# Optimization experiments

Measured on AMD Instinct MI355X. Metric: run time of the kernel, lower is better.

Reference implementation:

```python
import math
import jax
import jax.numpy as jnp
from jax import lax
import numpy as np

D_MODEL = 1024
BATCH = 4
SEQ = 4096
DEPTH = 4

GRID_W = 64
CTX_LEN = 256
EPS = 1e-6
N_BRANCH = 3
BRANCH_W = D_MODEL // 2
N_MOD = 9
D_FF = ((8 * D_MODEL // 3 + 255) // 256) * 256
CONV_W = 4
CONV_LEFT = 2
ML_HEADS = 4
ML_DV = BRANCH_W // ML_HEADS
ML_DK = ML_DV // 2
ML_QK = ML_HEADS * ML_DK
ML_V = BRANCH_W
ML_CHUNK = 64
LRU_WIDTH = BRANCH_W
LRU_BLOCKS = 8
LRU_BLOCK = LRU_WIDTH // LRU_BLOCKS
LRU_C = 8.0
DN_HEADS = 4
DN_DV = BRANCH_W // DN_HEADS
DN_DK = DN_DV
DN_K = DN_HEADS * DN_DK
DN_V = BRANCH_W
DN_CHUNK = 64
IN_WIDTHS = (ML_QK, ML_QK, ML_V, ML_V, 4 * ML_HEADS,
             LRU_WIDTH, LRU_WIDTH,
             DN_K, DN_K, DN_V, DN_V, 4 * DN_HEADS,
             N_BRANCH * D_MODEL)
D_IN = sum(IN_WIDTHS)


def rmsnorm(x, g):
    x32 = x.astype(jnp.float32)
    y = x32 * lax.rsqrt(jnp.mean(x32 * x32, axis=-1, keepdims=True) + EPS)
    return (y * g.astype(jnp.float32)).astype(x.dtype)


def l2norm(x):
    x32 = x.astype(jnp.float32)
    return (x32 * lax.rsqrt(jnp.sum(x32 * x32, axis=-1, keepdims=True) + EPS)).astype(x.dtype)


def modulate(x, g, shift, scale):
    return rmsnorm(x, g) * (1 + scale) + shift


def centred_conv(x, w):
    L = x.shape[1]
    xp = jnp.pad(x, ((0, 0), (CONV_LEFT, CONV_W - 1 - CONV_LEFT), (0, 0)))
    return sum(xp[:, j:j + L] * w[j] for j in range(CONV_W))


def to_chunks(a, T):
    B, L = a.shape[:2]
    return jnp.moveaxis(a.reshape((B, L // T, T) + a.shape[2:]), 1, 0)


def from_chunks(a):
    nc, B, T = a.shape[:3]
    return jnp.moveaxis(a, 0, 1).reshape((B, nc * T) + a.shape[3:])


def to_colmajor(a):
    B, S = a.shape[:2]
    rows = S // GRID_W
    a = a.reshape((B, rows, GRID_W) + a.shape[2:])
    return jnp.swapaxes(a, 1, 2).reshape((B, S) + a.shape[3:])


def from_colmajor(a):
    B, S = a.shape[:2]
    rows = S // GRID_W
    a = a.reshape((B, GRID_W, rows) + a.shape[2:])
    return jnp.swapaxes(a, 1, 2).reshape((B, S) + a.shape[3:])


def bidir_prefix(scan_fn, ctx_f, ctx_b, lat_f, lat_b, init):
    flip = lambda t: tuple(jnp.flip(a, axis=1) for a in t)
    st_f, yc_f = scan_fn(ctx_f, init)
    _, yl_f = scan_fn(lat_f, st_f)
    st_b, yc_b = scan_fn(flip(ctx_b), init)
    _, yl_b = scan_fn(flip(lat_b), st_b)
    return yc_f + jnp.flip(yc_b, axis=1), yl_f + jnp.flip(yl_b, axis=1)


def mlstm_scan(inp, state):
    dtype = inp[0].dtype
    q, k, v, ig, fg = (a.astype(jnp.float32) for a in inp)
    T = ML_CHUNK
    causal = jnp.tril(jnp.ones((T, T), dtype=bool))

    def step(carry, blk):
        C, n, m = carry
        qc, kc, vc, ic, fc = blk
        b = jnp.cumsum(jax.nn.log_sigmoid(fc), axis=1)
        logD = b[:, :, None, :] - b[:, None, :, :] + ic[:, None, :, :]
        logD = jnp.where(causal[None, :, :, None], logD, -jnp.inf)
        inter = b + m[:, None, :]
        m_t = jnp.maximum(inter, jnp.max(logD, axis=2))
        w_in = jnp.exp(inter - m_t)
        s = jnp.einsum('bthd,bshd->btsh', qc, kc) * jnp.exp(logD - m_t[:, :, None, :])
        num = jnp.einsum('btsh,bshv->bthv', s, vc) + w_in[..., None] * jnp.einsum('bthd,bhdv->bthv', qc, C)
        den = jnp.sum(s, axis=2) + w_in * jnp.einsum('bthd,bhd->bth', qc, n)
        h = num / jnp.maximum(jnp.abs(den), jnp.exp(-m_t))[..., None]
        bT = b[:, -1]
        log_ws = bT[:, None, :] - b + ic
        m_new = jnp.maximum(bT + m, jnp.max(log_ws, axis=1))
        ws = jnp.exp(log_ws - m_new[:, None, :])
        dec = jnp.exp(bT + m - m_new)
        C = dec[..., None, None] * C + jnp.einsum('bth,bthd,bthv->bhdv', ws, kc, vc)
        n = dec[..., None] * n + jnp.einsum('bth,bthd->bhd', ws, kc)
        return (C, n, m_new), h

    state, h = lax.scan(step, state, tuple(to_chunks(a, T) for a in (q, k, v, ig, fg)))
    return state, from_chunks(h).astype(dtype)


def _mlstm_prep(q, k, v, gt, gate_b):
    B, L, _ = q.shape
    q = q.reshape(B, L, ML_HEADS, ML_DK) * (ML_DK ** -0.5)
    k = k.reshape(B, L, ML_HEADS, ML_DK)
    v = v.reshape(B, L, ML_HEADS, ML_DV)
    gt = gt.reshape(B, L, 4, ML_HEADS) + gate_b
    return (q, k, v, gt[:, :, 0], gt[:, :, 2]), (q, k, v, gt[:, :, 1], gt[:, :, 3])


def _mlstm_out(h, o, norm_g):
    B, L = h.shape[:2]
    h = rmsnorm(h, norm_g.reshape(ML_HEADS, ML_DV)).reshape(B, L, ML_V)
    return h * jax.nn.sigmoid(o)


def mlstm_branch(pc, pl, gate_b, norm_g, with_ctx_out):
    fc, bc = _mlstm_prep(pc[0], pc[1], pc[2], pc[4], gate_b)
    fl, bl = _mlstm_prep(pl[0], pl[1], pl[2], pl[4], gate_b)
    B = pl[0].shape[0]
    init = (jnp.zeros((B, ML_HEADS, ML_DK, ML_DV), jnp.float32),
            jnp.zeros((B, ML_HEADS, ML_DK), jnp.float32),
            jnp.zeros((B, ML_HEADS), jnp.float32))
    hc, hl = bidir_prefix(mlstm_scan, fc, bc, fl, bl, init)
    yc = _mlstm_out(hc, pc[3], norm_g) if with_ctx_out else None
    return yc, _mlstm_out(hl, pl[3], norm_g)


def blockdiag(x, w):
    B, L, C = x.shape
    return jnp.einsum('blni,nij->blnj', x.reshape(B, L, LRU_BLOCKS, LRU_BLOCK), w).reshape(B, L, C)


def lru_scan(inp, h0):
    dtype = inp[1].dtype
    log_a, bx = (a.astype(jnp.float32) for a in inp)
    a = jnp.exp(log_a)
    bx = bx.at[:, 0].add(a[:, 0] * h0)
    comb = lambda l, r: (l[0] * r[0], r[0] * l[1] + r[1])
    _, h = lax.associative_scan(comb, (a, bx), axis=1)
    return h[:, -1], h.astype(dtype)


def _lru_prep(xb, conv_w, conv_b, w_a, b_a, w_x, b_x, lam):
    xc = centred_conv(xb, conv_w) + conv_b

    def direction(d):
        r = jax.nn.sigmoid(blockdiag(xc, w_a[d]) + b_a[d])
        i = jax.nn.sigmoid(blockdiag(xc, w_x[d]) + b_x[d])
        log_a = -LRU_C * jax.nn.softplus(-lam[d]) * r
        return (log_a, jnp.sqrt(-jnp.expm1(2 * log_a)) * (i * xc))

    return direction(0), direction(1)


def lru_branch(pc, pl, conv_w, conv_b, w_a, b_a, w_x, b_x, lam, with_ctx_out):
    fc, bc = _lru_prep(pc[0], conv_w, conv_b, w_a, b_a, w_x, b_x, lam)
    fl, bl = _lru_prep(pl[0], conv_w, conv_b, w_a, b_a, w_x, b_x, lam)
    init = jnp.zeros((pl[0].shape[0], LRU_WIDTH), jnp.float32)
    hc, hl = bidir_prefix(lru_scan, fc, bc, fl, bl, init)
    yc = hc * jax.nn.gelu(pc[1]) if with_ctx_out else None
    return yc, hl * jax.nn.gelu(pl[1])


def gdn_scan(inp, S0):
    dtype = inp[0].dtype
    q, k, v, g, beta = (a.astype(jnp.float32) for a in inp)
    T = DN_CHUNK
    incl = jnp.tril(jnp.ones((T, T), dtype=bool))
    strict = jnp.tril(jnp.ones((T, T), dtype=bool), -1)
    eye = jnp.eye(T, dtype=jnp.float32)

    def step(S, blk):
        qc, kc, vc, gc, bc = blk
        qc, kc, vc = (jnp.swapaxes(a, 1, 2) for a in (qc, kc, vc))
        gc, bc = jnp.swapaxes(gc, 1, 2), jnp.swapaxes(bc, 1, 2)
        G = jnp.cumsum(gc, axis=-1)
        diff = G[..., :, None] - G[..., None, :]
        gam = jnp.where(incl, jnp.exp(jnp.where(incl, diff, 0.0)), 0.0)
        A = jnp.where(strict, bc[..., :, None] * jnp.einsum('bhtd,bhsd->bhts', kc, kc) * gam, 0.0)
        rhs = jnp.concatenate([bc[..., None] * vc, bc[..., None] * kc * jnp.exp(G)[..., None]], axis=-1)
        sol = lax.linalg.triangular_solve(eye + A, rhs, left_side=True, lower=True, unit_diagonal=True)
        u, w = sol[..., :DN_DV], sol[..., DN_DV:]
        vnew = u - jnp.einsum('bhtk,bhkv->bhtv', w, S)
        o = (jnp.exp(G)[..., None] * jnp.einsum('bhtk,bhkv->bhtv', qc, S)
             + jnp.einsum('bhts,bhsv->bhtv', jnp.einsum('bhtk,bhsk->bhts', qc, kc) * gam, vnew))
        GT = G[..., -1]
        S = (jnp.exp(GT)[..., None, None] * S
             + jnp.einsum('bhs,bhsk,bhsv->bhkv', jnp.exp(GT[..., None] - G), kc, vnew))
        return S, jnp.swapaxes(o, 1, 2)

    S, o = lax.scan(step, S0, tuple(to_chunks(a, T) for a in (q, k, v, g, beta)))
    return S, from_chunks(o).astype(dtype)


def _gdn_prep(q, k, v, ba, conv_w, a_log, dt_bias):
    B, L, _ = q.shape
    qkv = jax.nn.silu(centred_conv(jnp.concatenate([q, k, v], axis=-1), conv_w))
    q, k, v = jnp.split(qkv, [DN_K, 2 * DN_K], axis=-1)
    q = l2norm(q.reshape(B, L, DN_HEADS, DN_DK)) * (DN_DK ** -0.5)
    k = l2norm(k.reshape(B, L, DN_HEADS, DN_DK))
    v = v.reshape(B, L, DN_HEADS, DN_DV)
    ba = ba.reshape(B, L, 4, DN_HEADS).astype(jnp.float32)
    beta = jax.nn.sigmoid(ba[:, :, 0:2])
    g = -jnp.exp(a_log.astype(jnp.float32)) * jax.nn.softplus(ba[:, :, 2:4] + dt_bias.astype(jnp.float32))
    return (q, k, v, g[:, :, 0], beta[:, :, 0]), (q, k, v, g[:, :, 1], beta[:, :, 1])


def _gdn_out(o, z, norm_g):
    B, L = o.shape[:2]
    z = z.reshape(B, L, DN_HEADS, DN_DV)
    return (rmsnorm(o, norm_g) * jax.nn.silu(z)).reshape(B, L, DN_V)


def dn_branch(pc, pl, conv_w, a_log, dt_bias, norm_g, with_ctx_out):
    fc, bc = _gdn_prep(pc[0], pc[1], pc[2], pc[4], conv_w, a_log, dt_bias)
    fl, bl = _gdn_prep(to_colmajor(pl[0]), to_colmajor(pl[1]), to_colmajor(pl[2]), to_colmajor(pl[4]),
# ... rest of the reference not shown
```

## Files before the change

### kernel.hip

```cpp
#include <hip/hip_runtime.h>
#include <hip/hip_cooperative_groups.h>
#include <cstdio>
namespace cg = cooperative_groups;

#define LAS __attribute__((address_space(3)))
#define DEVI __device__ __forceinline__
typedef unsigned short bf16_t;
typedef short bf16x8 __attribute__((ext_vector_type(8)));
typedef float f32x4 __attribute__((ext_vector_type(4)));
typedef float f32x2 __attribute__((ext_vector_type(2)));
typedef unsigned u32x4 __attribute__((ext_vector_type(4)));
typedef unsigned u32x2 __attribute__((ext_vector_type(2)));

constexpr int D = 1024, NBATCH = 4, SEQ = 4096, CTXL = 256, DEPTH = 4, DFF = 2816, DINP = 7936;
constexpr int MLAT = NBATCH * SEQ, MTOT = MLAT + NBATCH * CTXL;
constexpr int NCH = 68;
constexpr int C_MLQ = 0, C_MLK = 256, C_MLV = 512, C_MLO = 1024, C_MLG = 1536, C_LRX = 1552, C_LRY = 2064,
              C_DNQ = 2576, C_DNZ = 4112, C_DNBA = 4624, C_GATE = 4640, C_END = 7712;
constexpr float EPS = 1e-6f;

constexpr size_t SZ_WGU = (size_t)2 * DFF * D * 2, SZ_WDN = (size_t)D * DFF * 2;
constexpr size_t WS_MOD = 16384;
constexpr size_t WS_WGU = 1u << 20;
constexpr size_t WS_WDN = WS_WGU + 2 * SZ_WGU;
// ... 833 lines not shown
            const int mt = wid;
#pragma unroll
            for (int nt = 0; nt < 4; ++nt) {
                const u32x2 ur = ur4[nt];
                f32x4 a = (f32x4){0.f, 0.f, 0.f, 0.f};
#pragma unroll
                for (int kk = 0; kk < 4; ++kk) a = MFMA16(ldfrag(sST, 136, mt * 16, kk * 32, lane), ldfrag(sW, 136, nt * 16, kk * 32, lane), a);
                const int t = nt * 16 + fr, e0 = mt * 16 + fq * 4;
                sVN[(e0 + 0) * 72 + t] = (bf16_t)f2bf(__uint_as_float(ur[0] << 16) - a[0]); sVN[(e0 + 1) * 72 + t] = (bf16_t)f2bf(__uint_as_float(ur[0] & 0xffff0000u) - a[1]);
                sVN[(e0 + 2) * 72 + t] = (bf16_t)f2bf(__uint_as_float(ur[1] << 16) - a[2]); sVN[(e0 + 3) * 72 + t] = (bf16_t)f2bf(__uint_as_float(ur[1] & 0xffff0000u) - a[3]);
            }
#pragma unroll
            for (int ti = 0; ti < 2; ++ti) {
                const int tile = wid * 2 + ti, m2 = tile >> 2, n2 = tile & 3;
                f32x4 a = (f32x4){0.f, 0.f, 0.f, 0.f};
#pragma unroll
                for (int kk = 0; kk < 4; ++kk) a = MFMA16(ldfrag(sQ, 136, m2 * 16, kk * 32, lane), ldfrag(sK, 136, n2 * 16, kk * 32, lane), a);
                const int s = n2 * 16 + fr;
#pragma unroll
                for (int jj = 0; jj < 4; ++jj) { const int t = m2 * 16 + fq * 4 + jj; sA2[t * 72 + s] = (bf16_t)f2bf(s <= t ? a[jj] * __expf(sc[t] - sc[s]) : 0.f); }
            }
        }
        lbar();
        {
            const int nt = wid;
#pragma unroll
            for (int mt = 0; mt < 4; ++mt) {
                f32x4 a = (f32x4){0.f, 0.f, 0.f, 0.f};
#pragma unroll
                for (int kk = 0; kk < 4; ++kk) a = MFMA16(ldfrag(sQ, 136, mt * 16, kk * 32, lane), ldfrag(sST, 136, nt * 16, kk * 32, lane), a);
#pragma unroll
                for (int jj = 0; jj < 4; ++jj) a[jj] *= sc[128 + mt * 16 + fq * 4 + jj];
#pragma unroll
                for (int kk = 0; kk < 2; ++kk) a = MFMA16(ldfrag(sA2, 72, mt * 16, kk * 32, lane), ldfrag(sVN, 72, nt * 16, kk * 32, lane), a);
                const int e = nt * 16 + fr;
#pragma unroll
                for (int jj = 0; jj < 4; ++jj) { const int t = mt * 16 + fq * 4 + jj; const int i = dir ? 63 - t : t; if (dir) sO[i * 132 + e] += a[jj]; else sO[i * 132 + e] = a[jj]; }
            }
        }
        lbar();
    }
    {
        const PW p{opq64(pw0.ws)};
        unsigned char* shm = opq(shm_in);
        const int tid = MYTID;
        const int j = item % NCH, h = (item / NCH) & 3, b = item / (NCH * 4);
        bf16_t* P = (bf16_t*)(p.ws + WS_P);
        float* sO = (float*)(shm + 114688);
    {
        const int i = tid >> 3, e0 = (tid & 7) * 16;
        float v[16], ss = 0.f;
#pragma unroll
        for (int e = 0; e < 16; ++e) { v[e] = sO[i * 132 + e0 + e]; ss += v[e] * v[e]; }
        ss += __shfl_xor(ss, 1, 64); ss += __shfl_xor(ss, 2, 64); ss += __shfl_xor(ss, 4, 64);
        const float rs = rsqrtf(ss * (1.f / 128.f) + EPS);
        const int row = tok_row(true, 0, b, j, i);
        bf16_t* zp = P + (size_t)row * DINP + C_DNZ + h * 128 + e0;
        const float* g = pin(22) + l * 128 + e0;
#pragma unroll
        for (int half = 0; half < 2; ++half) {
            float z[8]; unpack8(*(const u32x4*)(zp + half * 8), z); float o[8];
#pragma unroll
            for (int e = 0; e < 8; ++e) o[e] = v[half * 8 + e] * rs * g[half * 8 + e] * z[e];
            bf16_t* zd = dry ? (bf16_t*)(p.ws + WS_GB) + (size_t)row * 512 + h * 128 + e0 : zp;
            *(u32x4*)(zd + half * 8) = pack8(o);
        }
    }
    lbar();
    }
    item = nitem;
    }
}

DEVI float ml_gates(const PW& p, const bf16_t* P, int l, int b, int c, int h, int dir, float* sc, int lane) {
    const int row = tok_row(false, dir, b, c, lane);
    const float ig = bf2f(P[(size_t)row * DINP + C_MLG + dir * 4 + h]) + pin(10)[l * 16 + dir * 4 + h];
    const float fg = bf2f(P[(size_t)row * DINP + C_MLG + (2 + dir) * 4 + h]) + pin(10)[l * 16 + (2 + dir) * 4 + h];
    float bb = logsig(fg);
#pragma unroll
    for (int o = 1; o < 64; o <<= 1) { const float t = __shfl_up(bb, o, 64); if (lane >= o) bb += t; }
    sc[lane] = bb; sc[64 + lane] = ig;
    return __shfl(bb, 63, 64);
}
DEVI void ml_prep_item(const PW& pw0, int l, int item, unsigned char* shm_in, int wv) {
    const PW p{opq64(pw0.ws)};
    unsigned char* shm = opq(shm_in);
    const int tid = MYTID, wid = __builtin_amdgcn_readfirstlane(tid >> 6), lane = tid & 63, fr = lane & 15, fq = lane >> 4;
    const int c = item % NCH, h = (item / NCH) & 3, b = (item / (NCH * 4)) & 3, dir = item / (NCH * 16);
    const bf16_t* P = (const bf16_t*)(p.ws + WS_P);
    bf16_t* sKT = (bf16_t*)shm;
    bf16_t* sVT = (bf16_t*)(shm + 9216);
    float* sc = (float*)(shm + 27648);
    const float* gp = (const float*)(p.ws + WS_GATES) + (size_t)(2176 + item) * 320;
    if (tid < 64) sc[128 + tid] = gp[128 + tid];
    {
        const int t = tid >> 3, cg8 = (tid & 7) * 8; const int row = tok_row(false, dir, b, c, t);
        float x[8]; unpack8(*(const u32x4*)(P + (size_t)row * DINP + C_MLK + h * 64 + cg8), x);
#pragma unroll
        for (int e = 0; e < 8; ++e) sKT[tix(cg8 + e, t)] = (bf16_t)f2bf(x[e]);
    }
#pragma unroll
    for (int r = 0; r < 2; ++r) {
        const int idx = tid + 512 * r, t = idx >> 4, cg8 = (idx & 15) * 8; const int row = tok_row(false, dir, b, c, t);
        float x[8]; unpack8(*(const u32x4*)(P + (size_t)row * DINP + C_MLV + h * 128 + cg8), x); const float w = gp[128 + t];
#pragma unroll
        for (int e = 0; e < 8; ++e) sVT[tix(cg8 + e, t)] = (bf16_t)f2bf(x[e] * w);
    }
    lbar();
    float* KV = (float*)(p.ws + WS_Y) + (size_t)item * 8192;
    {
        const int nt = wid;
#pragma unroll
        for (int mt = 0; mt < 4; ++mt) {
            f32x4 a = (f32x4){0.f, 0.f, 0.f, 0.f};
#pragma unroll
            for (int kk = 0; kk < 2; ++kk) a = MFMA16(ldfragT(sKT, mt * 16, kk * 32, lane), ldfragT(sVT, nt * 16, kk * 32, lane), a);
            *(f32x4*)(KV + (nt * 16 + fr) * 64 + mt * 16 + fq * 4) = a;
        }
    }
    if (tid < 64) { float s = 0.f;
        for (int t = 0; t < 64; ++t) s += sc[128 + t] * bf2f(sKT[tix(tid, t)]);
        ((float*)(p.ws + WS_SM + SM_MN))[item * 64 + tid] = s; }
    lbar();
}
DEVI void ml_seq(const PW& pw0, int gtid, int nthreads) {
    const PW p{opq64(pw0.ws)};
    const float* MSC = (const float*)(p.ws + WS_SM + SM_MSC);
    float* MM = (float*)(p.ws + WS_SM + SM_MM);
    for (int g = gtid; g < 32 * 4096 + 32 * 32; g += nthreads) {
        const bool isn = g >= 32 * 4096; const int gg = isn ? g - 32 * 4096 : g;
        const int chain = isn ? gg >> 5 : gg >> 12, e2 = isn ? gg & 31 : gg & 4095;
        float* base = isn ? (float*)(p.ws + WS_SM + SM_MN) + (size_t)chain * NCH * 64 + e2 * 2 : (float*)(p.ws + WS_Y) + (size_t)chain * NCH * 8192 + e2 * 2;
        const int stride = isn ? 64 : 8192;
        float m = 0.f; f32x2 C = (f32x2){0.f, 0.f};
        for (int c0 = 0; c0 < NCH; c0 += 17) {
            f32x2 kv[17]; f32x2 sc[17];
#pragma unroll
            for (int u = 0; u < 17; ++u) { kv[u] = *(const f32x2*)(base + (size_t)(c0 + u) * stride); sc[u] = *(const f32x2*)(MSC + (chain * NCH + c0 + u) * 2); }
#pragma unroll
            for (int u = 0; u < 17; ++u) {
                *(f32x2*)(base + (size_t)(c0 + u) * stride) = C;
                if (!isn && e2 == 0) MM[chain * NCH + c0 + u] = m;
                const float mn = fmaxf(sc[u][0] + m, sc[u][1]);
                const float a = __expf(sc[u][0] + m - mn), s = __expf(sc[u][1] - mn);
                C = C * a + kv[u] * s; m = mn;
            }
        }
    }
}
DEVI void ml_out_item(const PW& pw0, int l, int item, unsigned char* shm_in, int wv, int dry = 0) {
    const PW p{opq64(pw0.ws)};
    unsigned char* shm = opq(shm_in);
    const int tid = MYTID, wid = __builtin_amdgcn_readfirstlane(tid >> 6), lane = tid & 63, fr = lane & 15, fq = lane >> 4;
    const int j = item % NCH, h = (item / NCH) & 3, b = item / (NCH * 4);
    bf16_t* P = (bf16_t*)(p.ws + WS_P);
    bf16_t* sQ = (bf16_t*)shm;
    bf16_t* sK = (bf16_t*)(shm + 9216);
    bf16_t* sVT = (bf16_t*)(shm + 18432);
    bf16_t* sCT = (bf16_t*)(shm + 36864);
    bf16_t* sS = (bf16_t*)(shm + 55296);
    float* sO = (float*)(shm + 64512);
    float* sc = (float*)(shm + 98304);
#pragma unroll 1
    for (int dir = 0; dir < 2; ++dir) {
        const int c = dir_chunk(dir, j);
        const int it2 = ((dir * 4 + b) * 4 + h) * NCH + c;
        if (wid == 0) {
            const float* gp = (const float*)(p.ws + WS_GATES) + (size_t)(2176 + it2) * 320;
            const float m = ((const float*)(p.ws + WS_SM + SM_MM))[it2];
            const float bb = gp[lane], pm = gp[192 + lane];
            sc[lane] = bb; sc[64 + lane] = gp[64 + lane];
            const float mt = bb + fmaxf(m, pm);
            sc[128 + lane] = mt; sc[192 + lane] = __expf(bb + m - mt);
            sc[320 + lane] = ((const float*)(p.ws + WS_SM + SM_MN))[it2 * 64 + lane];
        }
        {
            const int t = tid >> 3, cg8 = (tid & 7) * 8; const int row = tok_row(false, dir, b, c, t);
            float x[8]; unpack8(*(const u32x4*)(P + (size_t)row * DINP + C_MLQ + h * 64 + cg8), x);
#pragma unroll
            for (int e = 0; e < 8; ++e) x[e] *= 0.125f;
            *(u32x4*)(sQ + t * 72 + cg8) = pack8(x);
            *(u32x4*)(sK + t * 72 + cg8) = *(const u32x4*)(P + (size_t)row * DINP + C_MLK + h * 64 + cg8);
        }
#pragma unroll
        for (int r = 0; r < 2; ++r) {
            const int idx = tid + 512 * r, t = idx >> 4, cg8 = (idx & 15) * 8; const int row = tok_row(false, dir, b, c, t);
            float x[8]; unpack8(*(const u32x4*)(P + (size_t)row * DINP + C_MLV + h * 128 + cg8), x);
#pragma unroll
            for (int e = 0; e < 8; ++e) sVT[tix(cg8 + e, t)] = (bf16_t)f2bf(x[e]);
        }
        {
            const float* CT = (const float*)(p.ws + WS_Y) + (size_t)it2 * 8192;
#pragma unroll
            for (int r = 0; r < 4; ++r) { const int idx = tid + 512 * r, e = idx >> 4, d4 = (idx & 15) * 4; const f32x4 v = *(const f32x4*)(CT + e * 64 + d4);
                u32x2 w; w[0] = pk2(v[0], v[1]); w[1] = pk2(v[2], v[3]); *(u32x2*)(sCT + e * 72 + d4) = w; }
        }
        lbar();
#pragma unroll
        for (int ti = 0; ti < 2; ++ti) {
            const int tile = wid * 2 + ti, m2 = tile >> 2, n2 = tile & 3;
            f32x4 a = (f32x4){0.f, 0.f, 0.f, 0.f};
#pragma unroll
            for (int kk = 0; kk < 2; ++kk) a = MFMA16(ldfrag(sQ, 72, m2 * 16, kk * 32, lane), ldfrag(sK, 72, n2 * 16, kk * 32, lane), a);
            const int s = n2 * 16 + fr;
#pragma unroll
            for (int jj = 0; jj < 4; ++jj) { const int t = m2 * 16 + fq * 4 + jj;
                sS[t * 72 + s] = (bf16_t)f2bf(s <= t ? a[jj] * __expf(sc[t] - sc[s] + sc[64 + s] - sc[128 + t]) : 0.f); }
        }
        lbar();
        if (tid < 64) {
            float ds = 0.f, qn = 0.f;
            for (int s = 0; s < 64; ++s) { ds += bf2f(sS[tid * 72 + s]); qn += bf2f(sQ[tid * 72 + s]) * sc[320 + s]; }
            const float den = ds + sc[192 + tid] * qn;
            sc[256 + tid] = 1.f / fmaxf(fabsf(den), __expf(-sc[128 + tid]));
        }
        lbar();
        {
            const int nt = wid;
#pragma unroll
            for (int mt = 0; mt < 4; ++mt) {
                f32x4 a = (f32x4){0.f, 0.f, 0.f, 0.f};
#pragma unroll
                for (int kk = 0; kk < 2; ++kk) a = MFMA16(ldfrag(sQ, 72, mt * 16, kk * 32, lane), ldfrag(sCT, 72, nt * 16, kk * 32, lane), a);
#pragma unroll
                for (int jj = 0; jj < 4; ++jj) a[jj] *= sc[192 + mt * 16 + fq * 4 + jj];
#pragma unroll
                for (int kk = 0; kk < 2; ++kk) a = MFMA16(ldfrag(sS, 72, mt * 16, kk * 32, lane), ldfragT(sVT, nt * 16, kk * 32, lane), a);
                const int e = nt * 16 + fr;
#pragma unroll
                for (int jj = 0; jj < 4; ++jj) { const int t = mt * 16 + fq * 4 + jj; const int i = dir ? 63 - t : t; const float hv = a[jj] * sc[256 + t];
                    if (dir) sO[i * 132 + e] += hv; else sO[i * 132 + e] = hv; }
            }
        }
        lbar();
    }
    {
        const int i = tid >> 3, e0 = (tid & 7) * 16;
        float v[16], ss = 0.f;
#pragma unroll
        for (int e = 0; e < 16; ++e) { v[e] = sO[i * 132 + e0 + e]; ss += v[e] * v[e]; }
        ss += __shfl_xor(ss, 1, 64); ss += __shfl_xor(ss, 2, 64); ss += __shfl_xor(ss, 4, 64);
        const float rs = rsqrtf(ss * (1.f / 128.f) + EPS);
        const int row = tok_row(false, 0, b, j, i);
        bf16_t* op = P + (size_t)row * DINP + C_MLO + h * 128 + e0;
        const float* g = pin(11) + l * 512 + h * 128 + e0;
#pragma unroll
        for (int half = 0; half < 2; ++half) {
            float z[8]; unpack8(*(const u32x4*)(op + half * 8), z); float o[8];
#pragma unroll
            for (int e = 0; e < 8; ++e) o[e] = v[half * 8 + e] * rs * g[half * 8 + e] * z[e];
            bf16_t* od = dry ? (bf16_t*)(p.ws + WS_GB) + (size_t)row * 512 + h * 128 + e0 : op;
            *(u32x4*)(od + half * 8) = pack8(o);
        }
    }
    lbar();
}

DEVI void lru_item(const PW& pw0, int l, int item, int mode, unsigned char* shm_in, int wv, int dry = 0) {
    const PW p{opq64(pw0.ws)};
    unsigned char* shm = opq(shm_in);
    const int tid = MYTID, wid = __builtin_amdgcn_readfirstlane(tid >> 6), lane = tid & 63, fr = lane & 15, fq = lane >> 4;
    const int n4 = item & 3, j = (item >> 2) % NCH, b = (item >> 2) / NCH; const bool isctx = j < 4;
    bf16_t* P = (bf16_t*)(p.ws + WS_P);
    bf16_t* sX = (bf16_t*)shm;
    const int p0 = (isctx ? j : j - 4) * 64;
    const float* cw = pin(12) + (size_t)l * 4 * 512; const float* cb = pin(13) + (size_t)l * 512;
    {
        const int ch = lane * 8, i0 = wid * 8;
        f32x4 w[4][2];
#pragma unroll
        for (int jj = 0; jj < 4; ++jj) { w[jj][0] = *(const f32x4*)(cw + jj * 512 + ch); w[jj][1] = *(const f32x4*)(cw + jj * 512 + ch + 4); }
        const f32x4 b0 = *(const f32x4*)(cb + ch), b1 = *(const f32x4*)(cb + ch + 4);
        u32x4 raw[11];
#pragma unroll
        for (int r = 0; r < 11; ++r) { const int row = pos_row(false, b, isctx, p0 + i0 + r - 2);
            raw[r] = (u32x4){0u, 0u, 0u, 0u}; if (row >= 0) raw[r] = *(const u32x4*)(P + (size_t)row * DINP + C_LRX + ch); }
#pragma unroll
        for (int i = 0; i < 8; ++i) {
            float a[8] = {b0[0], b0[1], b0[2], b0[3], b1[0], b1[1], b1[2], b1[3]};
#pragma unroll
            for (int jj = 0; jj < 4; ++jj) { float x[8]; unpack8(raw[i + jj], x);
#pragma unroll
                for (int e = 0; e < 4; ++e) { a[e] += w[jj][0][e] * x[e]; a[4 + e] += w[jj][1][e] * x[4 + e]; } }
            *(u32x4*)(sX + (i0 + i) * 520 + ch) = pack8(a);
        }
    }
    lbar();
    const int blk = wid;
    const bf16_t* WL = (const bf16_t*)(p.ws + WS_WLRU);
    float* LAGG = (float*)(p.ws + WS_SM + SM_LAGG);
    {
        const int ch = blk * 64 + n4 * 16 + fr;
        float hsum[4][4];
#pragma unroll
        for (int mt = 0; mt < 4; ++mt)
#pragma unroll
            for (int jj = 0; jj < 4; ++jj) hsum[mt][jj] = 0.f;
#pragma unroll
        for (int dir = 0; dir < 2; ++dir) {
            const bf16_t* wa = WL + (size_t)(0 * 16 + dir * 8 + blk) * 4096 + (n4 * 16 + fr) * 64 + fq * 8;
            const bf16_t* wx = WL + (size_t)(1 * 16 + dir * 8 + blk) * 4096 + (n4 * 16 + fr) * 64 + fq * 8;
            bf16x8 ba[2], bx[2];
#pragma unroll
            for (int kk = 0; kk < 2; ++kk) { ba[kk] = *(const bf16x8*)(wa + kk * 32); bx[kk] = *(const bf16x8*)(wx + kk * 32); }
            const int c = dir_chunk(dir, j);
            const size_t aidx = (((size_t)dir * 4 + b) * NCH + c) * 512 + ch;
            const float hin0 = mode ? LAGG[aidx * 2] : 0.f;
            const float bias_a = pin(15)[(size_t)l * 1024 + dir * 512 + ch], bias_x = pin(17)[(size_t)l * 1024 + dir * 512 + ch];
            const float cl = -8.f * softplus(-pin(18)[(size_t)l * 1024 + dir * 512 + ch]);
            float av[4][4], bv[4][4];
#pragma unroll
            for (int mt = 0; mt < 4; ++mt) {
                f32x4 aa = (f32x4){0.f, 0.f, 0.f, 0.f}, ax = aa;
#pragma unroll
                for (int kk = 0; kk < 2; ++kk) { const bf16x8 af = ldfrag(sX, 520, mt * 16, blk * 64 + kk * 32, lane); aa = MFMA16(af, ba[kk], aa); ax = MFMA16(af, bx[kk], ax); }
#pragma unroll
                for (int jj = 0; jj < 4; ++jj) {
                    const int t = mt * 16 + fq * 4 + jj;
                    const float rr = sigm(aa[jj] + bias_a), ii = sigm(ax[jj] + bias_x), la = cl * rr;
                    const float ea = __expf(la);
                    av[mt][jj] = ea;
                    bv[mt][jj] = __builtin_amdgcn_sqrtf(fmaxf(1.f - ea * ea, 0.f)) * ii * bf2f(sX[t * 520 + ch]);
                }
            }
            float hin = hin0;
            float Pc = 1.f, Hc = 0.f;
#pragma unroll
            for (int mi = 0; mi < 4; ++mi) {
                const int mt = dir ? 3 - mi : mi;
                float Pl = 1.f, Hl = 0.f;
#pragma unroll
                for (int ji = 0; ji < 4; ++ji) { const int jj = dir ? 3 - ji : ji; Pl = av[mt][jj] * Pl; Hl = av[mt][jj] * Hl + bv[mt][jj]; }
                float Pq[4], Hq[4];
#pragma unroll
                for (int q = 0; q < 4; ++q) { Pq[q] = __shfl(Pl, fr + 16 * q, 64); Hq[q] = __shfl(Hl, fr + 16 * q, 64); }
                if (mode == 0) {
#pragma unroll
                    for (int qi = 0; qi < 4; ++qi) { const int q = dir ? 3 - qi : qi; Hc = Pq[q] * Hc + Hq[q]; Pc = Pq[q] * Pc; }
// ... 82 lines not shown
#define XB_SPIN(cond, bar) do { unsigned _sp = 0; while (cond) { __builtin_amdgcn_s_sleep(1); \
    if ((++_sp & 255u) == 0u) { if (xb_ld(&(bar)[XB_TMO])) break; if (_sp > XB_SPIN_CAP) { atomicAdd(&(bar)[XB_TMO], 1u); break; } } } } while (0)
DEVI void xcd_barrier_complete(unsigned* bar, unsigned x, unsigned G, unsigned& nloc, unsigned& nx) {
    unsigned sum, cnt, mine, sp = 0u;
    for (;;) {
        sum = 0u; cnt = 0u; mine = 0u;
#pragma unroll
        for (unsigned j = 0; j < 16; ++j) { const unsigned c = xb_ld(&bar[XB_XCNT(j)]); sum += c; cnt += (c > 0u) ? 1u : 0u; mine = (j == x) ? c : mine; }
        if (sum == G) break;
        __builtin_amdgcn_s_sleep(1);
        if ((++sp & 255u) == 0u) { if (xb_ld(&bar[XB_TMO])) break; if (sp > XB_SPIN_CAP) { atomicAdd(&bar[XB_TMO], 1u); break; } }
    }
    nloc = mine > 0u ? mine : 1u; nx = cnt > 0u ? cnt : 1u;
}
DEVI void gsync(unsigned* bar, volatile LAS unsigned* st, int G, int wv) {
    asm volatile("s_waitcnt vmcnt(0)" ::: "memory");
    __syncthreads();
    const int ln = (int)__builtin_amdgcn_mbcnt_hi(~0u, __builtin_amdgcn_mbcnt_lo(~0u, 0u));
    if (wv == 0 && ln == 0) {
        __builtin_amdgcn_s_waitcnt(0);
        const unsigned x = xb_xcc_id();
        unsigned nloc = st[0], nx = st[1];
        if (nloc == 0u) { xcd_barrier_complete(bar, x, (unsigned)G, nloc, nx); st[0] = nloc; st[1] = nx; }
        const unsigned old = xb_add(&bar[XB_XSUB(x)], 1u);
        const unsigned gen = old / nloc;
        if (old + 1u == (gen + 1u) * nloc) {
            __builtin_amdgcn_fence(__ATOMIC_RELEASE, "agent");
            asm volatile("s_waitcnt vmcnt(0)" ::: "memory");
            const unsigned og = xb_add(&bar[XB_TOP], 1u);
            const unsigned tg = og / nx;
            if (og + 1u == (tg + 1u) * nx) xb_add(&bar[XB_TOPGEN], 1u);
            else XB_SPIN(xb_ld(&bar[XB_TOPGEN]) == tg, bar);
            __builtin_amdgcn_fence(__ATOMIC_ACQUIRE, "agent");
            xb_add(&bar[XB_XGEN(x)], 1u);
            asm volatile("s_waitcnt vmcnt(0)" ::: "memory");
        } else {
            XB_SPIN(xb_ld(&bar[XB_XGEN(x)]) == gen, bar);
            __builtin_amdgcn_fence(__ATOMIC_ACQUIRE, "agent");
            asm volatile("s_waitcnt vmcnt(0)" ::: "memory");
        }
    }
    __syncthreads();
}

__global__ void __launch_bounds__(512) mega(Params p) {
    extern __shared__ __attribute__((aligned(16))) unsigned char shm[];
    cg::grid_group grid = cg::this_grid();
    const int wv = __builtin_amdgcn_readfirstlane(threadIdx.x >> 6);
    const int G = gridDim.x, nwaves = G * 8, nthreads = G * 512;
#define TIDS const int tid = MYTID, wid = tid >> 6, lane = tid & 63, gwave = blockIdx.x * 8 + wid, gtid = blockIdx.x * 512 + tid; (void)gtid; (void)gwave; (void)lane;
    LAS unsigned char* lds = (LAS unsigned char*)shm;
#define WSQ unsigned char* ws = opq64(pw.ws); bf16_t* Hb = (bf16_t*)(ws + WS_H); bf16_t* Pb = (bf16_t*)(ws + WS_P); float* Yb = (float*)(ws + WS_Y); (void)Hb; (void)Pb; (void)Yb;

    const PW pw{p.ws};
    unsigned* bar = (unsigned*)p.ws;
    volatile LAS unsigned* xst = (volatile LAS unsigned*)((LAS unsigned char*)shm + (LDS_BYTES - 16));
    if (threadIdx.x == 0) { xst[0] = 0u; xst[1] = 0u; (void)xb_add(&bar[XB_XCNT(xb_xcc_id())], 1u); }
    __syncthreads();
    for (int rep = 0; rep < REP_CVT; ++rep) {
    mod_phase(pw, shm, wv);
    { TIDS convert_phase(pw, 0, shm, gwave, nwaves, wid, lane); }
    }
    grid.sync();
    { TIDS rowwise_phase(pw, 0, MTOT, 0, 0, 0.f, 0, 0, 0, 0, 0, gwave, nwaves, lane); }
    gsync(bar, xst, G, wv);

#pragma unroll 1
    for (int l = 0; l < DEPTH; ++l) {
        const bool last = l == DEPTH - 1;
#pragma unroll 1
        for (int f = 0; f < 2; ++f) {
            if (f == 1) {
                { WSQ pg8::Gemm g{Hb, (const bf16_t*)(ws + WS_WIN), 68, 31, D, D, 1, 0, 0, 0, 0, D, 0}; pg8::Order S; S.init(68, 31, 1, G, blockIdx.x);
                  pg8::EpiInProj E{Pb, DINP}; for (int rep = 0; rep < REP_GEMM; ++rep) pg8::gemm_phase(lds, g, S, E, wv); }
                gsync(bar, xst, G, wv);
                { TIDS gate_phase(pw, l, gwave, nwaves, lane); }
                gsync(bar, xst, G, wv);
#pragma unroll 1
                for (int rep2 = 0; rep2 < REP_PREPSEQ; ++rep2) {
#pragma unroll 1
                for (int rep = 0; rep < REP_PREP; ++rep)
                {
                    gdn_prep_all(pw, l, blockIdx.x, G, shm, wv);
                    for (int it = (blockIdx.x + G / 2) % G; it < 2176; it += G) for (int r3 = 0; r3 < REP_MLP; ++r3) ml_prep_item(pw, l, it, shm, wv);
                    for (int it = (blockIdx.x + G / 4) % G; it < 1088; it += G) for (int r3 = 0; r3 < REP_LRU0; ++r3) lru_item(pw, l, it, 0, shm, wv);
                }
                gsync(bar, xst, G, wv);
                for (int u = blockIdx.x; u < 256; u += G) gdn_seq_unit(pw, u, shm, wv);
                { TIDS ml_seq(pw, gtid, nthreads); }
                { TIDS lru_seq(pw, gtid, nthreads); }
                gsync(bar, xst, G, wv);
                }
                gdn_out_all(pw, l, blockIdx.x, G, last, shm, wv);
                for (int it = (blockIdx.x + G / 4) % G; it < 1088; it += G) { if (last && (it % NCH) < 4) continue; if (DRY_MO) ml_out_item(pw, l, it, shm, wv, 1); ml_out_item(pw, l, it, shm, wv); }
                for (int it = (blockIdx.x + G / 2) % G; it < 1088; it += G) { if (last && ((it >> 2) % NCH) < 4) continue; if (DRY_LO) lru_item(pw, l, it, 1, shm, wv, 1); lru_item(pw, l, it, 1, shm, wv); }
                gsync(bar, xst, G, wv);
                const int nM = last ? 64 : 68;
                { WSQ pg8::Gemm g{Pb, (const bf16_t*)(ws + WS_WBR), nM, 4, 512, DINP, 3, C_MLO, C_LRY, C_DNZ, D * 512, 512, 0}; pg8::Order S; S.init(nM, 4, 3, G, blockIdx.x);
                  pg8::EpiBranch E{Pb, (bf16_t*)Yb, Hb}; for (int rep = 0; rep < REP_BR; ++rep) pg8::gemm_phase(lds, g, S, E, wv); }
                gsync(bar, xst, G, wv);
                { WSQ pg8::Gemm g{Hb, (const bf16_t*)(ws + WS_WOUT), 64, 4, D, D, 1, 0, 0, 0, 0, D, 0}; pg8::Order S; S.init(64, 4, 1, G, blockIdx.x);
                  pg8::EpiBf16Y E{(bf16_t*)Yb, D}; for (int rep = 0; rep < REP_GEMM; ++rep) pg8::gemm_phase(lds, g, S, E, wv); }
                if (!last) { WSQ pg8::Gemm g{Hb, (const bf16_t*)(ws + WS_WOUT), 4, 4, 256, D, 4, 0, 0, 0, 256, D, 256}; pg8::Order S; S.init(4, 4, 4, G, blockIdx.x, 64, 1);
                  pg8::EpiF32 E{(float*)(ws + WS_GB), D, MLAT, (size_t)1024 * D}; pg8::gemm_phase(lds, g, S, E, wv); }
                gsync(bar, xst, G, wv);
                { TIDS if (DRY_ROW) { rowwise_phase(pw, 1, nM * 256, l, 5, 1.f, 3, l, 4, 6, 4, gwave, nwaves, lane, 1); } rowwise_phase(pw, 1, nM * 256, l, 5, 1.f, 3, l, 4, 6, 4, gwave, nwaves, lane); }
                gsync(bar, xst, G, wv);
            }
            const int nM = (last && f == 1) ? 64 : 68;
            { WSQ pg8::Gemm g{Hb, (const bf16_t*)(ws + WS_WGU + f * SZ_WGU), nM, 22, D, D, 1, 0, 0, 0, 0, D, 0}; pg8::Order S; S.init(nM, 22, 1, G, blockIdx.x);
              pg8::EpiSwiGLU E{Pb, DFF}; for (int rep = 0; rep < REP_GU; ++rep) pg8::gemm_phase(lds, g, S, E, wv); }
            gsync(bar, xst, G, wv);
            { WSQ pg8::Gemm g{Pb, (const bf16_t*)(ws + WS_WDN + f * SZ_WDN), 64, 4, DFF, DFF, 1, 0, 0, 0, 0, DFF, 0}; pg8::Order S; S.init(64, 4, 1, G, blockIdx.x);
              pg8::EpiBf16Y E{(bf16_t*)Yb, D}; for (int rep = 0; rep < REP_DN; ++rep) pg8::gemm_phase(lds, g, S, E, wv); }
            if (nM == 68) { WSQ pg8::Gemm g{Pb, (const bf16_t*)(ws + WS_WDN + f * SZ_WDN), 4, 4, 256, DFF, 11, 0, 0, 0, 256, DFF, 256}; pg8::Order S; S.init(4, 4, 11, G, blockIdx.x, 64, 1);
              pg8::EpiF32 E{(float*)(ws + WS_GB), D, MLAT, (size_t)1024 * D}; for (int rep = 0; rep < REP_DNC; ++rep) pg8::gemm_phase(lds, g, S, E, wv); }
            gsync(bar, xst, G, wv);
            if (f == 0) { TIDS if (DRY_ROW) { rowwise_phase(pw, 1, nM * 256, l, 2, 0.5f, 1, l, 2, 3, 11, gwave, nwaves, lane, 1); } rowwise_phase(pw, 1, nM * 256, l, 2, 0.5f, 1, l, 2, 3, 11, gwave, nwaves, lane); }
            else if (!last) { { TIDS if (DRY_ROW) { rowwise_phase(pw, 1, nM * 256, l, 8, 0.5f, 5, l + 1, 0, 0, 11, gwave, nwaves, lane, 1); } rowwise_phase(pw, 1, nM * 256, l, 8, 0.5f, 5, l + 1, 0, 0, 11, gwave, nwaves, lane); } for (int rep = 0; rep < REP_CVT; ++rep) { TIDS convert_phase(pw, l + 1, shm, gwave, nwaves, wid, lane); } }
            else { TIDS rowwise_phase(pw, 2, MLAT, l, 8, 0.5f, 5, 0, 0, 0, 0, gwave, nwaves, lane); }
            gsync(bar, xst, G, wv);
        }
    }
}

extern "C" void kernel_launch(void* const* d_in, const int* in_sizes, int n_in, void* d_out, int out_size, void* d_ws, size_t ws_size, hipStream_t stream) {
    static int grid = 0;
    if (grid == 0) {
        if (n_in != 25 || ws_size < WS_END) { fprintf(stderr, "kernel_launch: unexpected n_in %d or ws_size %zu (need %zu)\n", n_in, ws_size, (size_t)WS_END); grid = -1; return; }
        int dev = 0, cus = 0, per_cu = 0;
        hipGetDevice(&dev); hipDeviceGetAttribute(&cus, hipDeviceAttributeMultiprocessorCount, dev);
        if (hipFuncSetAttribute((const void*)mega, hipFuncAttributeMaxDynamicSharedMemorySize, LDS_BYTES) != hipSuccess) { fprintf(stderr, "kernel_launch: hipFuncSetAttribute failed\n"); grid = -1; return; }
        if (hipOccupancyMaxActiveBlocksPerMultiprocessor(&per_cu, (const void*)mega, 512, LDS_BYTES) != hipSuccess || per_cu < 1) { fprintf(stderr, "kernel_launch: occupancy query failed (%d)\n", per_cu); per_cu = 1; }
        (void)hipGetLastError();
        grid = cus * per_cu;
    }
    if (grid < 0) return;
    if (hipMemsetAsync(d_ws, 0, 16384, stream) != hipSuccess) { fprintf(stderr, "kernel_launch: memset failed\n"); return; }
    Params p{};
    for (int i = 0; i < 25; ++i) p.in[i] = (const float*)d_in[i];
    p.out = (float*)d_out; p.ws = (unsigned char*)d_ws;
    void* args[] = {&p};
    hipError_t e = hipLaunchCooperativeKernel((const void*)mega, dim3(grid), dim3(512), args, LDS_BYTES, stream);
    if (e != hipSuccess) fprintf(stderr, "cooperative launch failed: %s (grid %d)\n", hipGetErrorString(e), grid);
}
```

Measured before the change: 8.238 ms.

## Software-pipeline mLSTM prep and output item loads into registers across items

The mLSTM prep and output phases now prefetch the next item's global data (K, V, Q, chunk state, gate scalars) into registers while the current item's shared-memory work runs. Each item previously waited on its own global loads. The single-thread 64-step reductions for the normaliser and denominator are also split across 8 lanes with shuffle reductions, so all 512 threads take part. The prefetch adds register pressure, which may lower occupancy.

```diff
diff --git a/kernel.hip b/kernel.hip
--- a/kernel.hip
+++ b/kernel.hip
@@ -939,30 +939,45 @@
     sc[lane] = bb; sc[64 + lane] = ig;
     return __shfl(bb, 63, 64);
 }
-DEVI void ml_prep_item(const PW& pw0, int l, int item, unsigned char* shm_in, int wv) {
+struct MlPrepRaw { u32x4 k; u32x4 v[2]; float w[2]; float g; };
+DEVI void ml_prep_issue(const PW& p, int item, MlPrepRaw& R, int tid) {
+    const int c = item % NCH, h = (item / NCH) & 3, b = (item / (NCH * 4)) & 3, dir = item / (NCH * 16);
+    const bf16_t* P = (const bf16_t*)(p.ws + WS_P);
+    const float* gp = (const float*)(p.ws + WS_GATES) + (size_t)(2176 + item) * 320;
+    { const int t = tid >> 3, cg8 = (tid & 7) * 8; const int row = tok_row(false, dir, b, c, t); R.k = *(const u32x4*)(P + (size_t)row * DINP + C_MLK + h * 64 + cg8); }
+#pragma unroll
+    for (int r = 0; r < 2; ++r) { const int idx = tid + 512 * r, t = idx >> 4, cg8 = (idx & 15) * 8; const int row = tok_row(false, dir, b, c, t);
+        R.v[r] = *(const u32x4*)(P + (size_t)row * DINP + C_MLV + h * 128 + cg8); R.w[r] = gp[128 + t]; }
+    R.g = gp[128 + (tid & 63)];
+}
+DEVI void ml_prep_all(const PW& pw0, int l, int first, int G, unsigned char* shm_in, int wv) {
+    MlPrepRaw R;
+    if (first < 2176) { const PW p{opq64(pw0.ws)}; ml_prep_issue(p, first, R, MYTID); }
+#pragma unroll 1
+    for (int item = first; item < 2176; item += G) {
     const PW p{opq64(pw0.ws)};
     unsigned char* shm = opq(shm_in);
     const int tid = MYTID, wid = __builtin_amdgcn_readfirstlane(tid >> 6), lane = tid & 63, fr = lane & 15, fq = lane >> 4;
-    const int c = item % NCH, h = (item / NCH) & 3, b = (item / (NCH * 4)) & 3, dir = item / (NCH * 16);
-    const bf16_t* P = (const bf16_t*)(p.ws + WS_P);
     bf16_t* sKT = (bf16_t*)shm;
     bf16_t* sVT = (bf16_t*)(shm + 9216);
     float* sc = (float*)(shm + 27648);
-    const float* gp = (const float*)(p.ws + WS_GATES) + (size_t)(2176 + item) * 320;
-    if (tid < 64) sc[128 + tid] = gp[128 + tid];
+    if (tid < 64) sc[128 + tid] = R.g;
     {
-        const int t = tid >> 3, cg8 = (tid & 7) * 8; const int row = tok_row(false, dir, b, c, t);
-        float x[8]; unpack8(*(const u32x4*)(P + (size_t)row * DINP + C_MLK + h * 64 + cg8), x);
+        const int t = tid >> 3, cg8 = (tid & 7) * 8;
+        float x[8]; unpack8(R.k, x);
 #pragma unroll
         for (int e = 0; e < 8; ++e) sKT[tix(cg8 + e, t)] = (bf16_t)f2bf(x[e]);
     }
 #pragma unroll
     for (int r = 0; r < 2; ++r) {
-        const int idx = tid + 512 * r, t = idx >> 4, cg8 = (idx & 15) * 8; const int row = tok_row(false, dir, b, c, t);
-        float x[8]; unpack8(*(const u32x4*)(P + (size_t)row * DINP + C_MLV + h * 128 + cg8), x); const float w = gp[128 + t];
+        const int idx = tid + 512 * r, t = idx >> 4, cg8 = (idx & 15) * 8;
+        float x[8]; unpack8(R.v[r], x); const float w = R.w[r];
 #pragma unroll
         for (int e = 0; e < 8; ++e) sVT[tix(cg8 + e, t)] = (bf16_t)f2bf(x[e] * w);
     }
+    __builtin_amdgcn_sched_barrier(0);
+    if (item + G < 2176) ml_prep_issue(p, item + G, R, opaque(tid));
+    __builtin_amdgcn_sched_barrier(0);
     lbar();
     float* KV = (float*)(p.ws + WS_Y) + (size_t)item * 8192;
     {
@@ -975,10 +990,14 @@
             *(f32x4*)(KV + (nt * 16 + fr) * 64 + mt * 16 + fq * 4) = a;
         }
     }
-    if (tid < 64) { float s = 0.f;
-        for (int t = 0; t < 64; ++t) s += sc[128 + t] * bf2f(sKT[tix(tid, t)]);
-        ((float*)(p.ws + WS_SM + SM_MN))[item * 64 + tid] = s; }
+    {
+        const int d = tid >> 3, t0 = (tid & 7) * 8; float s = 0.f;
+#pragma unroll
+        for (int t = 0; t < 8; ++t) s += sc[128 + t0 + t] * bf2f(sKT[tix(d, t0 + t)]);
+        s += __shfl_xor(s, 1, 64); s += __shfl_xor(s, 2, 64); s += __shfl_xor(s, 4, 64);
+        if ((tid & 7) == 0) ((float*)(p.ws + WS_SM + SM_MN))[item * 64 + d] = s; }
     lbar();
+    }
 }
 DEVI void ml_seq(const PW& pw0, int gtid, int nthreads) {
     const PW p{opq64(pw0.ws)};
@@ -1005,53 +1024,75 @@
         }
     }
 }
-DEVI void ml_out_item(const PW& pw0, int l, int item, unsigned char* shm_in, int wv, int dry = 0) {
-    const PW p{opq64(pw0.ws)};
-    unsigned char* shm = opq(shm_in);
-    const int tid = MYTID, wid = __builtin_amdgcn_readfirstlane(tid >> 6), lane = tid & 63, fr = lane & 15, fq = lane >> 4;
+struct MlOutRaw { u32x4 q, k, v[2]; f32x4 ct[4]; float gb, gi, gpm, m, n; };
+DEVI void ml_out_issue(const PW& p, int item, int dir, MlOutRaw& R, int tid) {
+    const int lane = tid & 63;
     const int j = item % NCH, h = (item / NCH) & 3, b = item / (NCH * 4);
-    bf16_t* P = (bf16_t*)(p.ws + WS_P);
-    bf16_t* sQ = (bf16_t*)shm;
-    bf16_t* sK = (bf16_t*)(shm + 9216);
-    bf16_t* sVT = (bf16_t*)(shm + 18432);
-    bf16_t* sCT = (bf16_t*)(shm + 36864);
-    bf16_t* sS = (bf16_t*)(shm + 55296);
-    float* sO = (float*)(shm + 64512);
-    float* sc = (float*)(shm + 98304);
+    const int c = dir_chunk(dir, j);
+    const int it2 = ((dir * 4 + b) * 4 + h) * NCH + c;
+    const bf16_t* P = (const bf16_t*)(p.ws + WS_P);
+    { const int t = tid >> 3, cg8 = (tid & 7) * 8; const int row = tok_row(false, dir, b, c, t);
+      R.q = *(const u32x4*)(P + (size_t)row * DINP + C_MLQ + h * 64 + cg8); R.k = *(const u32x4*)(P + (size_t)row * DINP + C_MLK + h * 64 + cg8); }
+#pragma unroll
+    for (int r = 0; r < 2; ++r) { const int idx = tid + 512 * r, t = idx >> 4, cg8 = (idx & 15) * 8; const int row = tok_row(false, dir, b, c, t);
+        R.v[r] = *(const u32x4*)(P + (size_t)row * DINP + C_MLV + h * 128 + cg8); }
+    const float* CT = (const float*)(p.ws + WS_Y) + (size_t)it2 * 8192;
+#pragma unroll
+    for (int r = 0; r < 4; ++r) { const int idx = tid + 512 * r, e = idx >> 4, d4 = (idx & 15) * 4; R.ct[r] = *(const f32x4*)(CT + e * 64 + d4); }
+    const float* gp = (const float*)(p.ws + WS_GATES) + (size_t)(2176 + it2) * 320;
+    R.gb = gp[lane]; R.gi = gp[64 + lane]; R.gpm = gp[192 + lane];
+    R.m = ((const float*)(p.ws + WS_SM + SM_MM))[it2]; R.n = ((const float*)(p.ws + WS_SM + SM_MN))[it2 * 64 + lane];
+}
+DEVI void ml_out_all(const PW& pw0, int l, int first, int G, bool skipctx, unsigned char* shm_in, int wv) {
+    const int dry = 0;
+    MlOutRaw R;
+    int item = first;
+    while (item < 1088 && skipctx && (item % NCH) < 4) item += G;
+    if (item < 1088) { const PW p{opq64(pw0.ws)}; ml_out_issue(p, item, 0, R, MYTID); }
+#pragma unroll 1
+    while (item < 1088) {
+    int nitem = item + G;
+    while (nitem < 1088 && skipctx && (nitem % NCH) < 4) nitem += G;
 #pragma unroll 1
     for (int dir = 0; dir < 2; ++dir) {
-        const int c = dir_chunk(dir, j);
-        const int it2 = ((dir * 4 + b) * 4 + h) * NCH + c;
+        const PW p{opq64(pw0.ws)};
+        unsigned char* shm = opq(shm_in);
+        const int tid = MYTID, wid = __builtin_amdgcn_readfirstlane(tid >> 6), lane = tid & 63, fr = lane & 15, fq = lane >> 4;
+        bf16_t* sQ = (bf16_t*)shm;
+        bf16_t* sK = (bf16_t*)(shm + 9216);
+        bf16_t* sVT = (bf16_t*)(shm + 18432);
+        bf16_t* sCT = (bf16_t*)(shm + 36864);
+        bf16_t* sS = (bf16_t*)(shm + 55296);
+        float* sO = (float*)(shm + 64512);
+        float* sc = (float*)(shm + 98304);
         if (wid == 0) {
-            const float* gp = (const float*)(p.ws + WS_GATES) + (size_t)(2176 + it2) * 320;
-            const float m = ((const float*)(p.ws + WS_SM + SM_MM))[it2];
-            const float bb = gp[lane], pm = gp[192 + lane];
-            sc[lane] = bb; sc[64 + lane] = gp[64 + lane];
+            const float m = R.m, bb = R.gb, pm = R.gpm;
+            sc[lane] = bb; sc[64 + lane] = R.gi;
             const float mt = bb + fmaxf(m, pm);
             sc[128 + lane] = mt; sc[192 + lane] = __expf(bb + m - mt);
-            sc[320 + lane] = ((const float*)(p.ws + WS_SM + SM_MN))[it2 * 64 + lane];
+            sc[320 + lane] = R.n;
         }
         {
-            const int t = tid >> 3, cg8 = (tid & 7) * 8; const int row = tok_row(false, dir, b, c, t);
-            float x[8]; unpack8(*(const u32x4*)(P + (size_t)row * DINP + C_MLQ + h * 64 + cg8), x);
+            const int t = tid >> 3, cg8 = (tid & 7) * 8;
+            float x[8]; unpack8(R.q, x);
 #pragma unroll
             for (int e = 0; e < 8; ++e) x[e] *= 0.125f;
             *(u32x4*)(sQ + t * 72 + cg8) = pack8(x);
-            *(u32x4*)(sK + t * 72 + cg8) = *(const u32x4*)(P + (size_t)row * DINP + C_MLK + h * 64 + cg8);
+            *(u32x4*)(sK + t * 72 + cg8) = R.k;
         }
 #pragma unroll
         for (int r = 0; r < 2; ++r) {
-            const int idx = tid + 512 * r, t = idx >> 4, cg8 = (idx & 15) * 8; const int row = tok_row(false, dir, b, c, t);
-            float x[8]; unpack8(*(const u32x4*)(P + (size_t)row * DINP + C_MLV + h * 128 + cg8), x);
+            const int idx = tid + 512 * r, t = idx >> 4, cg8 = (idx & 15) * 8;
+            float x[8]; unpack8(R.v[r], x);
 #pragma unroll
             for (int e = 0; e < 8; ++e) sVT[tix(cg8 + e, t)] = (bf16_t)f2bf(x[e]);
         }
-        {
-            const float* CT = (const float*)(p.ws + WS_Y) + (size_t)it2 * 8192;
-#pragma unroll
-            for (int r = 0; r < 4; ++r) { const int idx = tid + 512 * r, e = idx >> 4, d4 = (idx & 15) * 4; const f32x4 v = *(const f32x4*)(CT + e * 64 + d4);
-                u32x2 w; w[0] = pk2(v[0], v[1]); w[1] = pk2(v[2], v[3]); *(u32x2*)(sCT + e * 72 + d4) = w; }
-        }
+#pragma unroll
+        for (int r = 0; r < 4; ++r) { const int idx = tid + 512 * r, e = idx >> 4, d4 = (idx & 15) * 4; const f32x4 v = R.ct[r];
+            u32x2 w; w[0] = pk2(v[0], v[1]); w[1] = pk2(v[2], v[3]); *(u32x2*)(sCT + e * 72 + d4) = w; }
+        __builtin_amdgcn_sched_barrier(0);
+        if (dir == 0) ml_out_issue(p, item, 1, R, opaque(tid)); else if (nitem < 1088) ml_out_issue(p, nitem, 0, R, opaque(tid));
+        __builtin_amdgcn_sched_barrier(0);
         lbar();
 #pragma unroll
         for (int ti = 0; ti < 2; ++ti) {
@@ -1065,11 +1106,14 @@
                 sS[t * 72 + s] = (bf16_t)f2bf(s <= t ? a[jj] * __expf(sc[t] - sc[s] + sc[64 + s] - sc[128 + t]) : 0.f); }
         }
         lbar();
-        if (tid < 64) {
-            float ds = 0.f, qn = 0.f;
-            for (int s = 0; s < 64; ++s) { ds += bf2f(sS[tid * 72 + s]); qn += bf2f(sQ[tid * 72 + s]) * sc[320 + s]; }
-            const float den = ds + sc[192 + tid] * qn;
-            sc[256 + tid] = 1.f / fmaxf(fabsf(den), __expf(-sc[128 + tid]));
+        {
+            const int t = tid >> 3, s0 = (tid & 7) * 8; float ds = 0.f, qn = 0.f;
+#pragma unroll
+            for (int s2 = 0; s2 < 8; ++s2) { ds += bf2f(sS[t * 72 + s0 + s2]); qn += bf2f(sQ[t * 72 + s0 + s2]) * sc[320 + s0 + s2]; }
+            ds += __shfl_xor(ds, 1, 64); ds += __shfl_xor(ds, 2, 64); ds += __shfl_xor(ds, 4, 64);
+            qn += __shfl_xor(qn, 1, 64); qn += __shfl_xor(qn, 2, 64); qn += __shfl_xor(qn, 4, 64);
+            const float den = ds + sc[192 + t] * qn;
+            if ((tid & 7) == 0) sc[256 + t] = 1.f / fmaxf(fabsf(den), __expf(-sc[128 + t]));
         }
         lbar();
         {
@@ -1091,6 +1135,13 @@
         }
         lbar();
     }
+    {
+        const PW p{opq64(pw0.ws)};
+        unsigned char* shm = opq(shm_in);
+        const int tid = MYTID;
+        const int j = item % NCH, h = (item / NCH) & 3, b = item / (NCH * 4);
+        bf16_t* P = (bf16_t*)(p.ws + WS_P);
+        float* sO = (float*)(shm + 64512);
     {
         const int i = tid >> 3, e0 = (tid & 7) * 16;
         float v[16], ss = 0.f;
@@ -1111,6 +1162,9 @@
         }
     }
     lbar();
+    }
+    item = nitem;
+    }
 }
 
 DEVI void lru_item(const PW& pw0, int l, int item, int mode, unsigned char* shm_in, int wv, int dry = 0) {
@@ -1359,7 +1413,7 @@
                 for (int rep = 0; rep < REP_PREP; ++rep)
                 {
                     gdn_prep_all(pw, l, blockIdx.x, G, shm, wv);
-                    for (int it = (blockIdx.x + G / 2) % G; it < 2176; it += G) for (int r3 = 0; r3 < REP_MLP; ++r3) ml_prep_item(pw, l, it, shm, wv);
+                    ml_prep_all(pw, l, (blockIdx.x + G / 2) % G, G, shm, wv);
                     for (int it = (blockIdx.x + G / 4) % G; it < 1088; it += G) for (int r3 = 0; r3 < REP_LRU0; ++r3) lru_item(pw, l, it, 0, shm, wv);
                 }
                 gsync(bar, xst, G, wv);
@@ -1369,7 +1423,7 @@
                 gsync(bar, xst, G, wv);
                 }
                 gdn_out_all(pw, l, blockIdx.x, G, last, shm, wv);
-                for (int it = (blockIdx.x + G / 4) % G; it < 1088; it += G) { if (last && (it % NCH) < 4) continue; if (DRY_MO) ml_out_item(pw, l, it, shm, wv, 1); ml_out_item(pw, l, it, shm, wv); }
+                ml_out_all(pw, l, (blockIdx.x + G / 4) % G, G, last, shm, wv);
                 for (int it = (blockIdx.x + G / 2) % G; it < 1088; it += G) { if (last && ((it >> 2) % NCH) < 4) continue; if (DRY_LO) lru_item(pw, l, it, 1, shm, wv, 1); lru_item(pw, l, it, 1, shm, wv); }
                 gsync(bar, xst, G, wv);
                 const int nM = last ? 64 : 68;
```

Result: faster. 8.035 ms (-2.5%).
